# Kernel tuning notes

Hardware: AMD Instinct MI355X
Metric: run time of the kernel (lower is better)

## Reference

```python
"""One layer of a parallel-head-group hybrid decoder trunk.

Inputs:  x (BATCH, SEQ, D_MODEL) float32, mem (BATCH, MEM_LEN, D_MODEL) float32,
         positions (BATCH, SEQ) int32 absolute token positions, plus per-layer weights.
Output:  (BATCH, SEQ, D_MODEL).

Per layer:
  h = h + W_out [ HGRN2 head group (4 heads) || sliding-window GQA head group (8 q heads) ](RMSNorm(h))
  h = h + CrossAttn_4heads(RMSNorm(h), RMSNorm(mem))
  h = h + W_down relu(W_up RMSNorm(h))^2
"""
import jax, jax.numpy as jnp
from jax import lax
import numpy as np

D_MODEL = 1024
BATCH = 16
SEQ = 2048
DEPTH = 1

MEM_LEN = 256
EPS = 1e-6

HG_HEADS = 4
HG_DK = 128
HG_DV = 128
HG_WIDTH = HG_HEADS * HG_DV
HG_KEY_WIDTH = HG_HEADS * HG_DK
HG_CHUNK = 64

SW_HEADS = 8
SW_KV_HEADS = 2
SW_GROUP = SW_HEADS // SW_KV_HEADS
SW_HEAD_DIM = 64
SW_WIDTH = SW_HEADS * SW_HEAD_DIM
WINDOW = 128
SW_BLOCK = 128
ROPE_THETA = 500000.0
ROT_DIM = SW_HEAD_DIM // 4

MIX_WIDTH = HG_WIDTH + SW_WIDTH
IN_SPLITS = (HG_KEY_WIDTH, HG_KEY_WIDTH, HG_WIDTH, HG_WIDTH,
             SW_WIDTH, SW_KV_HEADS * SW_HEAD_DIM, SW_KV_HEADS * SW_HEAD_DIM)
IN_WIDTH = sum(IN_SPLITS)

XA_HEADS = 4
XA_HEAD_DIM = 128
XA_WIDTH = XA_HEADS * XA_HEAD_DIM

D_FF = 4 * D_MODEL


def rms_norm(x, g):
    xf = x.astype(jnp.float32)
    y = xf * lax.rsqrt(jnp.mean(xf * xf, axis=-1, keepdims=True) + EPS)
    return (y * g.astype(jnp.float32)).astype(x.dtype)


def head_rms(t, g):
    return t * lax.rsqrt(jnp.mean(t * t, axis=-1, keepdims=True) + EPS) * g.astype(jnp.float32)


def partial_rope(t, positions):
    half = ROT_DIM // 2
    inv_freq = ROPE_THETA ** (-(jnp.arange(half, dtype=jnp.float32) * 2.0 / ROT_DIM))
    ang = positions.astype(jnp.float32)[..., None] * inv_freq
    cos = jnp.cos(ang)[:, :, None, :]
    sin = jnp.sin(ang)[:, :, None, :]
    x1 = t[..., :half]
    x2 = t[..., half:ROT_DIM]
    return jnp.concatenate([x1 * cos - x2 * sin, x2 * cos + x1 * sin, t[..., ROT_DIM:]], axis=-1)


def hgrn2_group(q, f_logit, i, g, lb, norm_g):
    """HGRN2: S_t = diag(f_t) S_{t-1} + (1 - f_t) i_t^T, o_t = S_t^T q_t, chunkwise.
    q, f_logit: (B, S, HG_HEADS*HG_DK); i, g: (B, S, HG_WIDTH); lb: (HG_KEY_WIDTH,)."""
    B, S, _ = q.shape
    H, C = HG_HEADS, HG_CHUNK
    nc = S // C
    qf = q.astype(jnp.float32).reshape(B, S, H, HG_DK)
    vf = i.astype(jnp.float32).reshape(B, S, H, HG_DV)
    lbh = lb.astype(jnp.float32).reshape(H, HG_DK)
    f = lbh + (1.0 - lbh) * jax.nn.sigmoid(f_logit.astype(jnp.float32).reshape(B, S, H, HG_DK))
    kf = 1.0 - f
    log_f = jnp.log(f)

    def to_chunks(t):
        return t.reshape(B, nc, C, H, t.shape[-1]).transpose(1, 0, 3, 2, 4)

    causal = jnp.tril(jnp.ones((C, C), dtype=bool))[:, :, None]

    def step(state, inp):
        qc, kc, vc, lfc = inp
        b = jnp.cumsum(lfc, axis=2)
        o_inter = jnp.einsum('bhik,bhkv->bhiv', qc * jnp.exp(b), state)
        diff = b[:, :, :, None, :] - b[:, :, None, :, :]
        decay = jnp.exp(jnp.where(causal, diff, -jnp.inf))
        scores = jnp.einsum('bhik,bhjk,bhijk->bhij', qc, kc, decay)
        o_intra = jnp.einsum('bhij,bhjv->bhiv', scores, vc)
        b_last = b[:, :, -1:, :]
        new_state = (jnp.exp(b_last[:, :, 0, :])[..., None] * state
                     + jnp.einsum('bhjk,bhjv->bhkv', kc * jnp.exp(b_last - b), vc))
        return new_state, o_inter + o_intra

    s0 = jnp.zeros((B, H, HG_DK, HG_DV), jnp.float32)
    _, o = lax.scan(step, s0, (to_chunks(qf), to_chunks(kf), to_chunks(vf), to_chunks(log_f)))
    o = o.transpose(1, 0, 3, 2, 4).reshape(B, S, H, HG_DV)
    gate = jax.nn.silu(g.astype(jnp.float32)).reshape(B, S, H, HG_DV)
    return (head_rms(o, norm_g) * gate).reshape(B, S, HG_WIDTH)


def swa_group(q, k, v, positions, q_norm_g, k_norm_g, sinks):
    """Causal sliding-window (WINDOW) GQA with per-head sinks, QK-norm, partial rotary,
    computed over banded blocks: query block n reads key blocks n-1 and n."""
    B, S, _ = q.shape
    nb = S // SW_BLOCK
    qf = partial_rope(head_rms(q.astype(jnp.float32).reshape(B, S, SW_HEADS, SW_HEAD_DIM), q_norm_g), positions)
    kf = partial_rope(head_rms(k.astype(jnp.float32).reshape(B, S, SW_KV_HEADS, SW_HEAD_DIM), k_norm_g), positions)
    vf = v.astype(jnp.float32).reshape(B, S, SW_KV_HEADS, SW_HEAD_DIM)

    qb = qf.reshape(B, nb, SW_BLOCK, SW_KV_HEADS, SW_GROUP, SW_HEAD_DIM)

    def band(t):
        tp = jnp.pad(t, ((0, 0), (SW_BLOCK, 0), (0, 0), (0, 0))).reshape(B, nb + 1, SW_BLOCK, SW_KV_HEADS, SW_HEAD_DIM)
        return jnp.concatenate([tp[:, :-1], tp[:, 1:]], axis=2)

    kw, vw = band(kf), band(vf)
    s = jnp.einsum('bnqhgd,bnkhd->bnhgqk', qb, kw) * (SW_HEAD_DIM ** -0.5)

    qi = jnp.arange(SW_BLOCK)[:, None]
    kj = jnp.arange(2 * SW_BLOCK)[None, :]
    dist = qi + SW_BLOCK - kj
    in_band = (dist >= 0) & (dist < WINDOW)
    blk = jnp.arange(nb)[:, None, None]
    valid = in_band[None] & (blk * SW_BLOCK + kj[None] - SW_BLOCK >= 0)
    s = jnp.where(valid[None, :, None, None], s, -jnp.inf)

    sink = sinks.astype(jnp.float32).reshape(SW_KV_HEADS, SW_GROUP)[None, None, :, :, None, None]
    m = jnp.maximum(jnp.max(s, axis=-1, keepdims=True), sink)
    p = jnp.exp(s - m)
    denom = jnp.sum(p, axis=-1, keepdims=True) + jnp.exp(sink - m)
    o = jnp.einsum('bnhgqk,bnkhd->bnqhgd', p / denom, vw)
    return o.reshape(B, S, SW_WIDTH)


def memory_cross_attention(hn, mn, wq, wkv, q_norm_g, k_norm_g, wo):
    B, S, _ = hn.shape
    M = mn.shape[1]
    q = head_rms((hn @ wq).astype(jnp.float32).reshape(B, S, XA_HEADS, XA_HEAD_DIM), q_norm_g)
    kv = (mn @ wkv).astype(jnp.float32)
    k = head_rms(kv[..., :XA_WIDTH].reshape(B, M, XA_HEADS, XA_HEAD_DIM), k_norm_g)
    v = kv[..., XA_WIDTH:].reshape(B, M, XA_HEADS, XA_HEAD_DIM)
    s = jnp.einsum('bshd,bmhd->bhsm', q, k) * (XA_HEAD_DIM ** -0.5)
    p = jax.nn.softmax(s, axis=-1)
    o = jnp.einsum('bhsm,bmhd->bshd', p, v).reshape(B, S, XA_WIDTH)
    return o.astype(hn.dtype) @ wo


def setup_inputs(seed: int = 0) -> dict:
    key = jax.random.key(seed)
    ks = jax.random.split(key, 24)
    f32 = jnp.float32

    def nrm(k, shape, scale):
        return jax.random.normal(k, shape, f32) * scale

    def gain(k, shape):
        return 1.0 + 0.02 * jax.random.normal(k, shape, f32)

    offs = jax.random.randint(ks[2], (BATCH, 1), 0, 4096, dtype=jnp.int32)
    positions = (offs + jnp.arange(SEQ, dtype=jnp.int32)[None, :]).astype(jnp.int32)
    return {
        "x": nrm(ks[0], (BATCH, SEQ, D_MODEL), 1.0),
        "mem": nrm(ks[1], (BATCH, MEM_LEN, D_MODEL), 1.0),
        "positions": positions,
        "norm1_g": gain(ks[3], (DEPTH, D_MODEL)),
        "w_in": nrm(ks[4], (DEPTH, D_MODEL, IN_WIDTH), D_MODEL ** -0.5),
        "hg_lower_bounds": nrm(ks[5], (DEPTH + 1, HG_KEY_WIDTH), 0.1),
        "hg_norm_g": gain(ks[6], (DEPTH, HG_DV)),
        "sw_q_norm_g": gain(ks[7], (DEPTH, SW_HEAD_DIM)),
        "sw_k_norm_g": gain(ks[8], (DEPTH, SW_HEAD_DIM)),
        "sw_sinks": nrm(ks[9], (DEPTH, SW_HEADS), 0.5),
        "w_out": nrm(ks[10], (DEPTH, MIX_WIDTH, D_MODEL), MIX_WIDTH ** -0.5),
        "norm2_g": gain(ks[11], (DEPTH, D_MODEL)),
        "mem_norm_g": gain(ks[12], (DEPTH, D_MODEL)),
        "xa_wq": nrm(ks[13], (DEPTH, D_MODEL, XA_WIDTH), D_MODEL ** -0.5),
        "xa_wkv": nrm(ks[14], (DEPTH, D_MODEL, 2 * XA_WIDTH), D_MODEL ** -0.5),
        "xa_q_norm_g": gain(ks[15], (DEPTH, XA_HEAD_DIM)),
        "xa_k_norm_g": gain(ks[16], (DEPTH, XA_HEAD_DIM)),
        "xa_wo": nrm(ks[17], (DEPTH, XA_WIDTH, D_MODEL), XA_WIDTH ** -0.5),
        "norm3_g": gain(ks[18], (DEPTH, D_MODEL)),
        "mlp_up": nrm(ks[19], (DEPTH, D_MODEL, D_FF), D_MODEL ** -0.5),
        "mlp_down": nrm(ks[20], (DEPTH, D_FF, D_MODEL), D_FF ** -0.5),
    }


def reference(x, mem, positions, norm1_g, w_in, hg_lower_bounds, hg_norm_g, sw_q_norm_g,
              sw_k_norm_g, sw_sinks, w_out, norm2_g, mem_norm_g, xa_wq, xa_wkv, xa_q_norm_g,
              xa_k_norm_g, xa_wo, norm3_g, mlp_up, mlp_down):
    lb_all = jnp.cumsum(jax.nn.softmax(hg_lower_bounds.astype(jnp.float32), axis=0), axis=0)
    split_points = [int(p) for p in np.cumsum(IN_SPLITS)[:-1]]
    h = x
    for l in range(DEPTH):
        hn = rms_norm(h, norm1_g[l])
        proj = hn @ w_in[l]
        hq, hf, hi, hg, sq, sk, sv = jnp.split(proj, split_points, axis=-1)
        y_hg = hgrn2_group(hq, hf, hi, hg, lb_all[l], hg_norm_g[l])
        y_sw = swa_group(sq, sk, sv, positions, sw_q_norm_g[l], sw_k_norm_g[l], sw_sinks[l])
        mix = jnp.concatenate([y_hg, y_sw], axis=-1).astype(h.dtype) @ w_out[l]
        h = h + mix
        hn = rms_norm(h, norm2_g[l])
        mn = rms_norm(mem, mem_norm_g[l])
        h = h + memory_cross_attention(hn, mn, xa_wq[l], xa_wkv[l], xa_q_norm_g[l], xa_k_norm_g[l], xa_wo[l])
        hn = rms_norm(h, norm3_g[l])
        a = jax.nn.relu(hn @ mlp_up[l])
        h = h + (a * a) @ mlp_down[l]
    return h
```

## Files before the change

### kernel.hip

```cpp
#include <hip/hip_runtime.h>
#include <hip/hip_cooperative_groups.h>
#include <cstdio>
#include <cstdint>
namespace cg = cooperative_groups;

#ifndef DIS_MASK
#define DIS_MASK 0
#endif
#ifndef MK_N_LAUNCHES
#define MK_N_LAUNCHES 1
#endif

#define LAS __attribute__((address_space(3)))
#define GAS __attribute__((address_space(1)))
typedef unsigned short bf16_t;
typedef short bf16x8 __attribute__((ext_vector_type(8)));
typedef float f32x4 __attribute__((ext_vector_type(4)));
typedef unsigned u32x4 __attribute__((ext_vector_type(4)));
typedef unsigned u32x2 __attribute__((ext_vector_type(2)));

constexpr int D = 1024, BATCH = 16, SEQ = 2048, M = BATCH * SEQ, MEMLEN = 256, MM = BATCH * MEMLEN;
constexpr int INW = 2816, FF = 4096;
constexpr float EPS = 1e-6f;

// ... 393 lines not shown
        for (int ai = 0; ai < 2; ++ai)
#pragma unroll
            for (int m = 0; m < 4; ++m) { const int row = row0 + ai * HALF + m * 16; const float rstd = (ACT == 0) ? frsq(ssv[ai][m] * (1.0f / D) + EPS) : 1.0f;
#pragma unroll
                for (int bj = 0; bj < 2; ++bj) { f32x4 a = acc[ai][bj][m][0] * rstd, b = acc[ai][bj][m][1] * rstd;
                    if (ACT == 1) {
#pragma unroll
                        for (int i = 0; i < 4; ++i) { const float x = fmaxf(a[i], 0.f), y = fmaxf(b[i], 0.f); a[i] = x * x; b[i] = y * y; } }
                    *(u32x4*)(O + (size_t)row * ldc + col0 + bj * HALF) = pack8(a, b); }
            }
    }
};
struct EpiAdd {
    const bf16_t* baseb; float* out; const float* sumsq;
    __device__ __forceinline__ void operator()(Acc& acc, const Unit& u, int wr, int wc, int fr, int fq) const {
        asm volatile("" : "+v"(fr), "+v"(fq));
        const int row0 = u.pm * BM + wr * 64 + fr, col0 = u.pn * BM + wc * 32 + 8 * fq;
        u32x4 rw[2][4][2]; float ssv[2][4];
#pragma unroll
        for (int ai = 0; ai < 2; ++ai)
#pragma unroll
            for (int m = 0; m < 4; ++m) { ssv[ai][m] = sumsq[row0 + ai * HALF + m * 16];
#pragma unroll
                for (int bj = 0; bj < 2; ++bj) rw[ai][m][bj] = *(const u32x4*)(baseb + (size_t)(row0 + ai * HALF + m * 16) * D + col0 + bj * HALF); }
        __builtin_amdgcn_sched_barrier(0);
#pragma unroll
        for (int ai = 0; ai < 2; ++ai)
#pragma unroll
            for (int m = 0; m < 4; ++m) { const size_t o_ = (size_t)(row0 + ai * HALF + m * 16) * D + col0; const float r2 = 1.0f / (ssv[ai][m] * (1.0f / D) + EPS);
#pragma unroll
                for (int bj = 0; bj < 2; ++bj) { const u32x4 w = rw[ai][m][bj];
                    const f32x4 h0 = (f32x4){bflo(w.x), bfhi(w.x), bflo(w.y), bfhi(w.y)} + acc[ai][bj][m][0] * r2, h1 = (f32x4){bflo(w.z), bfhi(w.z), bflo(w.w), bfhi(w.w)} + acc[ai][bj][m][1] * r2;
                    *(f32x4*)(out + o_ + bj * HALF) = h0; *(f32x4*)(out + o_ + bj * HALF + 4) = h1; } }
    }
};
}


#define XB_TMO      128
#define XB_XCNT(j)  (256  + 64 * (j))
#define XB_XSUB(j)  (1280 + 64 * (j))
#define XB_XGEN(j)  (2304 + 64 * (j))
#define XB_TOP      3328
#define XB_TOPGEN   3392
#define XB_SPIN_CAP (1u << 18)
__device__ __forceinline__ unsigned xb_ld(unsigned* p)              { return __hip_atomic_load(p, __ATOMIC_RELAXED, __HIP_MEMORY_SCOPE_AGENT); }
__device__ __forceinline__ unsigned xb_add(unsigned* p, unsigned v) { return __hip_atomic_fetch_add(p, v, __ATOMIC_RELAXED, __HIP_MEMORY_SCOPE_AGENT); }
__device__ __forceinline__ unsigned xb_xcc_id() { return (unsigned)__builtin_amdgcn_s_getreg((3 << 11) | 20) & 0xFu; }
#define XB_SPIN(cond, bar) do { unsigned _sp = 0; while (cond) { __builtin_amdgcn_s_sleep(1); \
    if ((++_sp & 255u) == 0u) { if (xb_ld(&(bar)[XB_TMO])) break; if (_sp > XB_SPIN_CAP) { atomicAdd(&(bar)[XB_TMO], 1u); break; } } } } while (0)
struct XcdBarrier { unsigned* bar; unsigned x; volatile LAS unsigned* st; };
__device__ __forceinline__ XcdBarrier xcd_barrier_post(unsigned* bar, volatile LAS unsigned* st) {
    XcdBarrier b; b.bar = bar; b.x = xb_xcc_id(); b.st = st;
    if (threadIdx.x == 0) st[2] = xb_add(&bar[XB_XCNT(b.x)], 1u);
    return b;
}
#define XB_LCNT(j)  (3456 + 64 * (j))
__device__ __forceinline__ void xcc_local_barrier(const XcdBarrier& b, unsigned nloc) {
    asm volatile("s_waitcnt vmcnt(0)" ::: "memory");
    __syncthreads();
    if (threadIdx.x == 0) {
        __builtin_amdgcn_s_waitcnt(0);
        const unsigned old = xb_add(&b.bar[XB_LCNT(b.x)], 1u);
        const unsigned target = (old / nloc + 1u) * nloc;
        XB_SPIN(xb_ld(&b.bar[XB_LCNT(b.x)]) < target, b.bar);
        __builtin_amdgcn_fence(__ATOMIC_ACQUIRE, "agent");
        asm volatile("s_waitcnt vmcnt(0)" ::: "memory");
    }
    __syncthreads();
}
__device__ __forceinline__ void xcd_barrier_complete(unsigned* bar, unsigned x, unsigned& nloc, unsigned& nx) {
    const unsigned G = gridDim.x * gridDim.y * gridDim.z;
    unsigned sum, cnt, mine, sp = 0u;
    for (;;) {
        sum = 0u; cnt = 0u; mine = 0u;
#pragma unroll
        for (unsigned j = 0; j < 16; ++j) { const unsigned c = xb_ld(&bar[XB_XCNT(j)]); sum += c; cnt += (c > 0u) ? 1u : 0u; mine = (j == x) ? c : mine; }
        if (sum == G) break;
        __builtin_amdgcn_s_sleep(1);
        if ((++sp & 255u) == 0u) { if (xb_ld(&bar[XB_TMO])) break; if (sp > XB_SPIN_CAP) { atomicAdd(&bar[XB_TMO], 1u); break; } }
    }
    nloc = mine > 0u ? mine : 1u; nx = cnt > 0u ? cnt : 1u;
}
#define XB_PRE(j)   (3968 + 8 * (j))
__device__ __forceinline__ void pre_arrive(const XcdBarrier& b) {
    asm volatile("s_waitcnt vmcnt(0)" ::: "memory");
    __syncthreads();
    if (threadIdx.x == 0) {
        __builtin_amdgcn_fence(__ATOMIC_RELEASE, "agent");
        asm volatile("s_waitcnt vmcnt(0)" ::: "memory");
        xb_add(&b.bar[XB_PRE(b.x)], 1u);
    }
}
__device__ __forceinline__ void pre_wait(const XcdBarrier& b) {
    if (threadIdx.x == 0) {
        const unsigned G = gridDim.x * gridDim.y * gridDim.z; unsigned sp = 0u;
        for (;;) { unsigned sum = 0u;
#pragma unroll
            for (unsigned j = 0; j < 16; ++j) sum += xb_ld(&b.bar[XB_PRE(j)]);
            if (sum == G) break;
            __builtin_amdgcn_s_sleep(1);
            if ((++sp & 255u) == 0u) { if (xb_ld(&b.bar[XB_TMO])) break; if (sp > XB_SPIN_CAP) { atomicAdd(&b.bar[XB_TMO], 1u); break; } } }
        __builtin_amdgcn_fence(__ATOMIC_ACQUIRE, "agent");
        asm volatile("s_waitcnt vmcnt(0)" ::: "memory");
    }
    __syncthreads();
}
__device__ __forceinline__ void xcd_barrier_arrive(const XcdBarrier& b) {
    asm volatile("s_waitcnt vmcnt(0)" ::: "memory");
    __syncthreads();
    if (threadIdx.x == 0) {
        unsigned* bar = b.bar;
        __builtin_amdgcn_s_waitcnt(0);
        unsigned nloc = b.st[0], nx = b.st[1];
        if (nloc == 0u) { xcd_barrier_complete(bar, b.x, nloc, nx); b.st[0] = nloc; b.st[1] = nx; }
        const unsigned old = xb_add(&bar[XB_XSUB(b.x)], 1u);
        const unsigned gen = old / nloc;
        if (old + 1u == (gen + 1u) * nloc) {
            __builtin_amdgcn_fence(__ATOMIC_RELEASE, "agent");
            asm volatile("s_waitcnt vmcnt(0)" ::: "memory");
            const unsigned og = xb_add(&bar[XB_TOP], 1u);
            const unsigned tg = og / nx;
            if (og + 1u == (tg + 1u) * nx) xb_add(&bar[XB_TOPGEN], 1u);
            else XB_SPIN(xb_ld(&bar[XB_TOPGEN]) == tg, bar);
            xb_add(&bar[XB_XGEN(b.x)], 1u);
            asm volatile("s_waitcnt vmcnt(0)" ::: "memory");
            b.st[5] = 1u;
        } else b.st[5] = 0u;
        b.st[4] = gen;
    }
}
__device__ __forceinline__ void xcd_barrier_wait(const XcdBarrier& b) {
    asm volatile("s_waitcnt vmcnt(0)" ::: "memory");
    __syncthreads();
    if (threadIdx.x == 0) {
        if (b.st[5] == 0u) { const unsigned gen = b.st[4]; XB_SPIN(xb_ld(&b.bar[XB_XGEN(b.x)]) == gen, b.bar); }
        __builtin_amdgcn_fence(__ATOMIC_ACQUIRE, "agent");
        asm volatile("s_waitcnt vmcnt(0)" ::: "memory");
    }
    __syncthreads();
}
__device__ __forceinline__ void xcd_barrier(const XcdBarrier& b) {
    asm volatile("s_waitcnt vmcnt(0)" ::: "memory");
    __syncthreads();
    if (threadIdx.x == 0) {
        unsigned* bar = b.bar;
        __builtin_amdgcn_s_waitcnt(0);
        unsigned nloc = b.st[0], nx = b.st[1];
        if (nloc == 0u) { xcd_barrier_complete(bar, b.x, nloc, nx); b.st[0] = nloc; b.st[1] = nx; }
        const unsigned old = xb_add(&bar[XB_XSUB(b.x)], 1u);
        const unsigned gen = old / nloc;
        if (old + 1u == (gen + 1u) * nloc) {
            __builtin_amdgcn_fence(__ATOMIC_RELEASE, "agent");
            asm volatile("s_waitcnt vmcnt(0)" ::: "memory");
            const unsigned og = xb_add(&bar[XB_TOP], 1u);
            const unsigned tg = og / nx;
            if (og + 1u == (tg + 1u) * nx) xb_add(&bar[XB_TOPGEN], 1u);
            else XB_SPIN(xb_ld(&bar[XB_TOPGEN]) == tg, bar);
            __builtin_amdgcn_fence(__ATOMIC_ACQUIRE, "agent");
            xb_add(&bar[XB_XGEN(b.x)], 1u);
            asm volatile("s_waitcnt vmcnt(0)" ::: "memory");
        } else {
            XB_SPIN(xb_ld(&bar[XB_XGEN(b.x)]) == gen, bar);
            __builtin_amdgcn_fence(__ATOMIC_ACQUIRE, "agent");
            asm volatile("s_waitcnt vmcnt(0)" ::: "memory");
        }
    }
    __syncthreads();
}

struct Args { const void* in[21]; float* out; unsigned char* ws; int ph_lo, ph_hi; };
struct Frame {
    LAS unsigned char* lds; int tid, lane, wave, G, bid;
    const float *x, *mem, *g1, *w_in, *hlb, *hng, *qng, *kng, *sinks, *w_out, *g2, *gm, *wq, *wkv, *xqg, *xkg, *wo, *g3, *wup, *wdn; const int* pos;
    float* out; unsigned char* ws;
};

__device__ __forceinline__ void p0_transpose_item(const float* W, int K, int N, bf16_t* WT, int dest_row0, const float* gain, LAS float* scr, int k0, int n0, int lane) {
    float wv[32];
#pragma unroll
    for (int i = 0; i < 32; ++i) { const int kk = 2 * i + (lane >> 5); wv[i] = W[(size_t)(k0 + kk) * N + n0 + (lane & 31)]; }
    if (gain) {
#pragma unroll
        for (int i = 0; i < 32; ++i) wv[i] *= gain[k0 + 2 * i + (lane >> 5)]; }
#pragma unroll
    for (int i = 0; i < 32; ++i) { const int kk = 2 * i + (lane >> 5); scr[kk * 33 + (lane & 31)] = wv[i]; }
    asm volatile("s_waitcnt lgkmcnt(0)" ::: "memory");
    const int c = lane & 7;
#pragma unroll
    for (int j = 0; j < 4; ++j) { const int n = (lane >> 3) + 8 * j; const LAS float* s = scr + (8 * c) * 33 + n;
        u32x4 o; o.x = pk2(s[0 * 33], s[1 * 33]); o.y = pk2(s[2 * 33], s[3 * 33]); o.z = pk2(s[4 * 33], s[5 * 33]); o.w = pk2(s[6 * 33], s[7 * 33]);
        *(u32x4*)(WT + (size_t)(dest_row0 + n) * K + k0 + 8 * c) = o; }
    asm volatile("s_waitcnt lgkmcnt(0)" ::: "memory");
}
__device__ __forceinline__ int win_dest(int c) {
    if (c < 512) return 256 * (c >> 7) + (c & 127);
    if (c < 1024) { const int cc = c - 512; return 256 * (cc >> 7) + 128 + (cc & 127); }
    if (c < 2048) return c;
    const int base = (c < 2560) ? 2048 + 256 * ((c - 2048) >> 8) : 2560;
    const int L = (c < 2560) ? ((c - 2048) & 255) : (c - 2560);
    const int wc = L >> 6, bj = (L & 63) >> 5;
    return base + 128 * bj + 32 * wc + (L & 31);
}
template <int NR> __device__ __forceinline__ void rms_rows_to_bf16(const float* x, const float* g, bf16_t* o, int row0, int rstride, int nrows, int lane) {
    f32x4 v[NR][4];
#pragma unroll
    for (int r = 0; r < NR; ++r) { const int rr = (row0 + r * rstride < nrows) ? row0 + r * rstride : row0; const f32x4* xr = (const f32x4*)(x + (size_t)rr * D) + lane;
#pragma unroll
        for (int j = 0; j < 4; ++j) v[r][j] = xr[64 * j]; }
    __builtin_amdgcn_sched_barrier(0);
    const f32x4* gr = (const f32x4*)g + lane;
    f32x4 gg[4];
#pragma unroll
    for (int j = 0; j < 4; ++j) gg[j] = gr[64 * j];
#pragma unroll
    for (int r = 0; r < NR; ++r) { float s = 0.f;
#pragma unroll
        for (int j = 0; j < 4; ++j) s += (v[r][j].x * v[r][j].x + v[r][j].y * v[r][j].y) + (v[r][j].z * v[r][j].z + v[r][j].w * v[r][j].w);
        const float rstd = 1.f / sqrtf(wave_sum(s) * (1.f / D) + EPS);
        if (row0 + r * rstride >= nrows) continue;
        u32x2* o8 = (u32x2*)(o + (size_t)(row0 + r * rstride) * D) + lane;
#pragma unroll
        for (int j = 0; j < 4; ++j) { u32x2 w; w.x = pk2(v[r][j].x * rstd * gg[j].x, v[r][j].y * rstd * gg[j].y); w.y = pk2(v[r][j].z * rstd * gg[j].z, v[r][j].w * rstd * gg[j].w); o8[64 * j] = w; } }
}
constexpr int I_IN = 16 * 88, I_KV = 16 * 32, I_OUT = 16 * 32, I_Q = 16 * 16, I_O = 8 * 32, I_UP = 16 * 128, I_DN = 64 * 32;
constexpr int ITEMS_EARLY = I_IN + I_KV, ITEMS_ALL = ITEMS_EARLY + I_OUT + I_Q + I_O + I_UP + I_DN;
__device__ __forceinline__ void transpose_items(Frame& F, int it0, int it1, int gw, int NGW) {
    LAS float* scr = (LAS float*)(F.lds + F.wave * 16384);
    bf16_t* Win_t = (bf16_t*)(F.ws + WS_WIN); bf16_t* Wout_t = (bf16_t*)(F.ws + WS_WOUT); bf16_t* Wq_t = (bf16_t*)(F.ws + WS_WQ); bf16_t* Wkv_t = (bf16_t*)(F.ws + WS_WKV);
    bf16_t* Wo_t = (bf16_t*)(F.ws + WS_WO); bf16_t* Wup_t = (bf16_t*)(F.ws + WS_WUP); bf16_t* Wdn_t = (bf16_t*)(F.ws + WS_WDN);
    for (int it = it0 + gw; it < it1; it += NGW) {
        int r = it;
        if (r < I_IN) { const int kb = r / 88, nb = r % 88; p0_transpose_item(F.w_in, D, INW, Win_t, win_dest(32 * nb), nullptr, scr, 64 * kb, 32 * nb, F.lane); continue; } r -= I_IN;
        if (r < I_KV) { const int kb = r / 32, nb = r % 32; p0_transpose_item(F.wkv, D, D, Wkv_t, 32 * nb, nullptr, scr, 64 * kb, 32 * nb, F.lane); continue; } r -= I_KV;
        if (r < I_OUT) { const int kb = r / 32, nb = r % 32; p0_transpose_item(F.w_out, D, D, Wout_t, 32 * nb, nullptr, scr, 64 * kb, 32 * nb, F.lane); continue; } r -= I_OUT;
        if (r < I_Q) { const int kb = r / 16, nb = r % 16; p0_transpose_item(F.wq, D, 512, Wq_t, 32 * nb, F.g2, scr, 64 * kb, 32 * nb, F.lane); continue; } r -= I_Q;
        if (r < I_O) { const int kb = r / 32, nb = r % 32; p0_transpose_item(F.wo, 512, D, Wo_t, 32 * nb, nullptr, scr, 64 * kb, 32 * nb, F.lane); continue; } r -= I_O;
        if (r < I_UP) { const int kb = r / 128, nb = r % 128; p0_transpose_item(F.wup, D, FF, Wup_t, 32 * nb, F.g3, scr, 64 * kb, 32 * nb, F.lane); continue; } r -= I_UP;
        { const int kb = r / 32, nb = r % 32; p0_transpose_item(F.wdn, FF, D, Wdn_t, 32 * nb, nullptr, scr, 64 * kb, 32 * nb, F.lane); }
    }
}
__device__ __forceinline__ void p0_main(Frame& F, int wb, int nw, bool all) {
    const int gw = wb * 8 + F.wave, NGW = nw * 8;
    transpose_items(F, 0, all ? ITEMS_ALL : I_IN, gw, NGW);
    bf16_t* HN1 = (bf16_t*)(F.ws + WS_HN1); bf16_t* MN = (bf16_t*)(F.ws + WS_MN);
    for (int m = gw; m < M; m += 4 * NGW) rms_rows_to_bf16<4>(F.x, F.g1, HN1, m, NGW, M, F.lane);
    if (all) for (int m = gw; m < MM; m += 2 * NGW) rms_rows_to_bf16<2>(F.mem, F.gm, MN, m, NGW, MM, F.lane);
    for (int e = wb * 512 + F.tid; e < 2 * 65536; e += nw * 512) ((float*)(F.ws + WS_SS2))[e] = 0.f;
    float* rope = (float*)(F.ws + WS_ROPE);
    for (int e = wb * 512 + F.tid; e < M * 8; e += nw * 512) { const int row = e >> 3, j = e & 7;
        const double inv_rev = (double)exp2f(-(float)j * (0.125f * 18.931568569324174f)) * 0.15915494309189535;
        const double rev = (double)F.pos[row] * inv_rev; const float fr = (float)(rev - rint(rev));
        rope[row * 16 + j] = __builtin_amdgcn_cosf(fr); rope[row * 16 + 8 + j] = __builtin_amdgcn_sinf(fr); }
    if (wb == 0) { float* LB = (float*)(F.ws + WS_LB); for (int k = F.tid; k < 512; k += 512) LB[k] = 1.0f / (1.0f + expf(F.hlb[512 + k] - F.hlb[k])); }
}

__device__ __forceinline__ void hgrn_simple(Frame& F, int b, int h) {
    LAS float* qs = (LAS float*)F.lds; LAS float* ks = qs + 64 * 128; LAS float* vs = ks + 64 * 128; LAS float* op = vs + 64 * 128;
    const bf16_t* QT = (const bf16_t*)(F.ws + WS_QT); const bf16_t* KT = (const bf16_t*)(F.ws + WS_KT); const bf16_t* V = (const bf16_t*)(F.ws + WS_V); const bf16_t* SG = (const bf16_t*)(F.ws + WS_SG);
    const float* ELAST = (const float*)(F.ws + WS_ELAST); bf16_t* MIX = (bf16_t*)(F.ws + WS_MIX);
    const int v = F.tid & 127, kg = F.tid >> 7;
    float S[32];
#pragma unroll
    for (int i = 0; i < 32; ++i) S[i] = 0.f;
    for (int c = 0; c < 32; ++c) {
        const int row0 = b * SEQ + c * 64;
        __syncthreads();
        for (int e = F.tid; e < 64 * 128; e += 512) { const int t = e >> 7, k = e & 127; const size_t o = (size_t)(row0 + t) * 512 + h * 128 + k;
            qs[e] = bf2f(QT[o]); ks[e] = bf2f(KT[o]); vs[e] = bf2f(V[o]); }
        __syncthreads();
        for (int tg = 0; tg < 4; ++tg) {
            for (int tt = 0; tt < 16; ++tt) { const int t = tg * 16 + tt; const float vv = vs[t * 128 + v]; float ao = 0.f;
#pragma unroll
                for (int kk = 0; kk < 32; ++kk) { S[kk] += ks[t * 128 + 32 * kg + kk] * vv; ao += S[kk] * qs[t * 128 + 32 * kg + kk]; }
                op[(kg * 16 + tt) * 128 + v] = ao; }
            __syncthreads();
#pragma unroll
            for (int rr = 0; rr < 2; ++rr) { const int tt = F.wave * 2 + rr, row = row0 + tg * 16 + tt;
                float o0 = 0.f, o1 = 0.f;
#pragma unroll
                for (int g = 0; g < 4; ++g) { o0 += op[(g * 16 + tt) * 128 + F.lane]; o1 += op[(g * 16 + tt) * 128 + F.lane + 64]; }
                const float rstd = 1.0f / sqrtf(wave_sum(o0 * o0 + o1 * o1) * (1.0f / 128.0f) + EPS);
                const size_t so = (size_t)row * 512 + h * 128;
                MIX[(size_t)row * 1024 + h * 128 + F.lane] = (bf16_t)f2bf(o0 * rstd * F.hng[F.lane] * bf2f(SG[so + F.lane]));
                MIX[(size_t)row * 1024 + h * 128 + F.lane + 64] = (bf16_t)f2bf(o1 * rstd * F.hng[F.lane + 64] * bf2f(SG[so + F.lane + 64])); }
            __syncthreads();
        }
        const float* el = ELAST + (size_t)(row0 >> 6) * 512 + h * 128 + 32 * kg;
#pragma unroll
        for (int kk = 0; kk < 32; ++kk) S[kk] *= el[kk];
    }
}
__device__ __forceinline__ void swa_simple(Frame& F, int row, int hq) {
    const bf16_t* SQ = (const bf16_t*)(F.ws + WS_SQ); const bf16_t* SK = (const bf16_t*)(F.ws + WS_SK); const bf16_t* SV = (const bf16_t*)(F.ws + WS_SV); bf16_t* MIX = (bf16_t*)(F.ws + WS_MIX);
    const int t = row & (SEQ - 1), kvh = hq >> 2, lane = F.lane;
    const float q = bf2f(SQ[(size_t)row * 512 + hq * 64 + lane]);
    const int nk = (t + 1 < 128) ? t + 1 : 128; const int r0 = row - nk + 1;
    float s0 = -INFINITY, s1 = -INFINITY;
    for (int j = 0; j < nk; ++j) { const float d = wave_sum(q * bf2f(SK[(size_t)(r0 + j) * 128 + kvh * 64 + lane]));
        if (lane == (j & 63)) { if (j < 64) s0 = d; else s1 = d; } }
    const float sink = F.sinks[hq] * 1.4426950408889634f;
    const float mx = fmaxf(wave_max(fmaxf(s0, s1)), sink);
    const float p0 = exp2f(s0 - mx), p1 = exp2f(s1 - mx);
    const float den = wave_sum(p0 + p1) + exp2f(sink - mx);
    float o = 0.f;
    for (int j = 0; j < nk; ++j) { const float p = __shfl(j < 64 ? p0 : p1, j & 63); o += p * bf2f(SV[(size_t)(r0 + j) * 128 + kvh * 64 + lane]); }
    MIX[(size_t)row * 1024 + 512 + hq * 64 + lane] = (bf16_t)f2bf(o / den);
}
__device__ __forceinline__ void kn_item(Frame& F, int item) {
    const bf16_t* KVM = (const bf16_t*)(F.ws + WS_KVM); bf16_t* KN = (bf16_t*)(F.ws + WS_KN);
    const int r = item >> 2, h = item & 3, lane = F.lane;
    const unsigned w = *(const unsigned*)(KVM + (size_t)r * 1024 + h * 128 + 2 * lane);
    const float a = bflo(w), b = bfhi(w);
    const float rstd = 1.0f / sqrtf(wave_sum(a * a + b * b) * (1.0f / 128.0f) + EPS);
    *(unsigned*)(KN + (size_t)r * 512 + h * 128 + 2 * lane) = pk2(a * rstd * F.xkg[2 * lane], b * rstd * F.xkg[2 * lane + 1]);
}
__device__ __forceinline__ void kn_items(Frame& F, int it0, int stride) {
    const bf16_t* KVM = (const bf16_t*)(F.ws + WS_KVM); bf16_t* KN = (bf16_t*)(F.ws + WS_KN);
    const int lane = F.lane; const float g0 = F.xkg[2 * lane], g1 = F.xkg[2 * lane + 1];
    for (int it = it0; it < MM * 4; it += 4 * stride) {
        unsigned w[4];
#pragma unroll
        for (int j = 0; j < 4; ++j) { const int item = it + j * stride; w[j] = (item < MM * 4) ? *(const unsigned*)(KVM + (size_t)(item >> 2) * 1024 + (item & 3) * 128 + 2 * lane) : 0u; }
        __builtin_amdgcn_sched_barrier(0);
#pragma unroll
        for (int j = 0; j < 4; ++j) { const int item = it + j * stride; const float a = bflo(w[j]), b = bfhi(w[j]);
            const float rstd = 1.0f / sqrtf(wave_sum(a * a + b * b) * (1.0f / 128.0f) + EPS);
            if (item < MM * 4) *(unsigned*)(KN + (size_t)(item >> 2) * 512 + (item & 3) * 128 + 2 * lane) = pk2(a * rstd * g0, b * rstd * g1); }
    }
}
__device__ __forceinline__ void xattn_simple(Frame& F, int row, int h) {
    const bf16_t* QX = (const bf16_t*)(F.ws + WS_QX); const bf16_t* KN = (const bf16_t*)(F.ws + WS_KN); const bf16_t* KVM = (const bf16_t*)(F.ws + WS_KVM); bf16_t* XO = (bf16_t*)(F.ws + WS_XO);
    const int b = row >> 11, lane = F.lane;
    const unsigned qw = *(const unsigned*)(QX + (size_t)row * 512 + h * 128 + 2 * lane);
    float q0 = bflo(qw), q1 = bfhi(qw);
    const float rstd = 1.0f / sqrtf(wave_sum(q0 * q0 + q1 * q1) * (1.0f / 128.0f) + EPS) * 0.08838834764831845f;
    q0 *= rstd * F.xqg[2 * lane]; q1 *= rstd * F.xqg[2 * lane + 1];
// ... 311 lines not shown
        };
        auto hgrn_finalize = [&](int cc, int tb2) __attribute__((always_inline)) {
            const int vb = w - 4; const size_t row0 = rbase + 64 * cc;
            bf16_t* mxb = MIX + row0 * 1024 + colh + 32 * vb;
            const LAS float* rq = rowsq + (cc & 1) * 256; const LAS unsigned char* sb_ = stg + (cc & 1) * 20480 + tb2 * 2560;
#pragma unroll
            for (int j = 0; j < 2; ++j) { const int idx = lane + 64 * j, row = idx >> 2, c8 = idx & 3, t = 32 * tb2 + row;
                const u32x4 sg = sgp[tb2][j];
                const float rstd = frsq(((rq[t] + rq[64 + t]) + (rq[128 + t] + rq[192 + t])) * (1.0f / 128.0f) + EPS);
                const u32x4 a = *(const LAS u32x4*)(sb_ + row * 80 + c8 * 16);
                u32x4 ov; ov.x = cvtpk(bflo(a.x) * rstd * bflo(sg.x), bfhi(a.x) * rstd * bfhi(sg.x)); ov.y = cvtpk(bflo(a.y) * rstd * bflo(sg.y), bfhi(a.y) * rstd * bfhi(sg.y));
                ov.z = cvtpk(bflo(a.z) * rstd * bflo(sg.z), bfhi(a.z) * rstd * bfhi(sg.z)); ov.w = cvtpk(bflo(a.w) * rstd * bflo(sg.w), bfhi(a.w) * rstd * bfhi(sg.w));
                *(u32x4*)(mxb + (unsigned)(t * 1024 + 8 * c8)) = ov; }
        };
        for (int c = 0; c < 32; ++c) {
            const LAS unsigned char* Qi = img + (c & 1) * 49152; const LAS unsigned char* Ki = Qi + 16384;
            u32x4 tmp[12]; f32x4 etmp = {0.f, 0.f, 0.f, 0.f};
            const size_t nrow0 = rbase + 64 * ((c + 1 < 32) ? c + 1 : c);
            const unsigned ploff = (unsigned)(ht >> 4) * 512u + 8u * (unsigned)(ht & 15);
#pragma unroll
            for (int i = 0; i < 12; ++i) { const int tensor = i >> 2;
                const bf16_t* tb_ = (tensor == 0 ? QT : tensor == 1 ? KT : V) + nrow0 * 512 + colh + (i & 3) * 8192;
                tmp[i] = *(const u32x4*)(tb_ + ploff); }
            if (ht < 32) etmp = *(const f32x4*)(ELAST + (nrow0 >> 6) * 512 + colh + (unsigned)(4 * ht));
            if (c > 0) hgrn_finalize(c - 1, 0);
            hgrn_sgload(c, 0);
            if (w < 7) {
                f32x16 acc;
#pragma unroll
                for (int r = 0; r < 16; ++r) acc[r] = 0.f;
#pragma unroll
                for (int kh = 0; kh < 2; ++kh) {
                    bf16x8 kfr[4], qfr[4];
#pragma unroll
                    for (int kq = 0; kq < 4; ++kq) { const int ks = 4 * kh + kq; const unsigned o_ = ((ks & 1) ? rbo : rbe) + 512 * (ks >> 1); kfr[kq] = *(const LAS bf16x8*)(Ki + 8192 * sb + o_); qfr[kq] = *(const LAS bf16x8*)(Qi + 8192 * tb + o_); }
                    __builtin_amdgcn_sched_barrier(0);
#pragma unroll
                    for (int kq = 0; kq < 4; ++kq) acc = MFMA32(kfr[kq], qfr[kq], acc);
                    __builtin_amdgcn_sched_barrier(0);
                }
                if (sb == tb) {
#pragma unroll
                    for (int r = 0; r < 16; ++r) { const int sl = (r & 3) + 8 * (r >> 2) + 4 * hi; if (sl > r32) acc[r] = 0.f; } }
                *(LAS bf16x8*)(pfrag + (tile * 2 + 0) * 1024 + lane * 16) = pack_step(acc, 0);
                *(LAS bf16x8*)(pfrag + (tile * 2 + 1) * 1024 + lane * 16) = pack_step(acc, 1);
            }
            HG_BAR();
            if (c + 1 < 32) {
                LAS unsigned char* dst = img + ((c + 1) & 1) * 49152;
#pragma unroll
                for (int i = 0; i < 12; ++i) { const int tensor = i >> 2, rem = ht + 256 * (i & 3), r = rem >> 4, ch = rem & 15;
                    *(LAS u32x4*)(dst + tensor * 16384 + offa<2048>(r, ch)) = tmp[i]; }
                if (ht < 32) *(LAS f32x4*)(elds + ((c + 1) & 1) * 128 + 4 * ht) = etmp;
            }
            if (c > 0) hgrn_finalize(c - 1, 1);
            hgrn_sgload(c, 1);
            HG_BAR();
        }
        hgrn_finalize(31, 0); hgrn_finalize(31, 1);
    }
}

constexpr int NPHASE = 9;
__global__ void __launch_bounds__(512, 2) layer_fwd(Args args) {
    extern __shared__ __attribute__((aligned(16))) unsigned char lds_raw[];
    Frame F;
    F.lds = (LAS unsigned char*)lds_raw; F.tid = threadIdx.x; F.lane = F.tid & 63; F.wave = __builtin_amdgcn_readfirstlane(F.tid >> 6); F.G = gridDim.x; F.bid = blockIdx.x;
    F.x = (const float*)args.in[0]; F.mem = (const float*)args.in[1]; F.pos = (const int*)args.in[2]; F.g1 = (const float*)args.in[3]; F.w_in = (const float*)args.in[4];
    F.hlb = (const float*)args.in[5]; F.hng = (const float*)args.in[6]; F.qng = (const float*)args.in[7]; F.kng = (const float*)args.in[8]; F.sinks = (const float*)args.in[9];
    F.w_out = (const float*)args.in[10]; F.g2 = (const float*)args.in[11]; F.gm = (const float*)args.in[12]; F.wq = (const float*)args.in[13]; F.wkv = (const float*)args.in[14];
    F.xqg = (const float*)args.in[15]; F.xkg = (const float*)args.in[16]; F.wo = (const float*)args.in[17]; F.g3 = (const float*)args.in[18]; F.wup = (const float*)args.in[19]; F.wdn = (const float*)args.in[20];
    F.out = args.out; F.ws = args.ws;
    unsigned char* ws = args.ws;
    const int lo = args.ph_lo, hi = args.ph_hi;
#ifndef PH_MASK
#define PH_MASK 0x1ff
#endif
#define IN(k) (((PH_MASK >> (k)) & 1) && lo <= (k) && (k) < hi)
#ifndef GSYNC_SEAM
#define GSYNC_SEAM 0
#endif
    if (F.tid < 64) ((LAS unsigned*)(F.lds + LDSCTL_OFF))[F.tid] = 0u;
    __syncthreads();
    XcdBarrier xbar = xcd_barrier_post((unsigned*)(ws + WS_CTL) + 4096, (volatile LAS unsigned*)(F.lds + LDSCTL_OFF) + 8);
    int vb_ = F.bid; bool xl_ok = false;
#define LSEAM(k) do { if (IN(k) && IN((k) + 1)) { if (xl_ok) xcc_local_barrier(xbar, (unsigned)(F.G >> 3)); else xcd_barrier(xbar); } } while (0)
#define SEAM(k) do { if (IN(k) && IN((k) + 1)) { if ((k) == GSYNC_SEAM) cg::this_grid().sync(); else xcd_barrier(xbar); } } while (0)
    float* ss2 = (float*)(ws + WS_SS2); float* ss3 = (float*)(ws + WS_SS3);

#ifndef DUP_MASK
#define DUP_MASK 0
#endif
#define NREP(k) (1 + ((DUP_MASK >> (k)) & 1))
    const bool hsplit = F.G >= 128;
    pg8::EpiP1 EP1{(bf16_t*)(ws + WS_QT), (bf16_t*)(ws + WS_KT), (bf16_t*)(ws + WS_V), (bf16_t*)(ws + WS_SG), (bf16_t*)(ws + WS_SQ), (bf16_t*)(ws + WS_SK), (bf16_t*)(ws + WS_SV), (bf16_t*)(ws + WS_KVM),
                   (float*)(ws + WS_ELAST), (const float*)(ws + WS_LB), F.qng, F.kng, (const float*)(ws + WS_ROPE)};
    if (IN(0)) {
        if (!hsplit) p0_main(F, F.bid, F.G, true);
        else {
            const int gw = F.bid * 8 + F.wave, NGW = F.G * 8;
            transpose_items(F, I_IN, I_IN + I_KV, gw, NGW);
            for (int m = gw; m < MM; m += 2 * NGW) rms_rows_to_bf16<2>(F.mem, F.gm, (bf16_t*)(ws + WS_MN), m, NGW, MM, F.lane);
            pre_arrive(xbar);
            if (F.bid >= F.G - 64) {
                pre_wait(xbar);
                pg8::Sched S; S.A0 = (const char*)(ws + WS_HN1); S.B0 = (const char*)(ws + WS_WIN); S.A1 = (const char*)(ws + WS_MN); S.B1 = (const char*)(ws + WS_WKV);
                S.nM0 = M / 256; S.nN0 = 1; S.n0 = 0; S.n1 = (MM / 256) * 4; S.G = 64; S.c = F.bid - (F.G - 64); S.tstep = (size_t)256 * D * 2; S.nrep = 1;
                pg8::gemm_phase<pg8::EpiP1, true, true>(F.lds, D, S, EP1);
            } else p0_main(F, F.bid, F.G - 64, false);
        }
    }
    SEAM(0);
    if (IN(1)) {
        pg8::Sched S; S.A0 = (const char*)(ws + WS_HN1); S.B0 = (const char*)(ws + WS_WIN); S.A1 = (const char*)(ws + WS_MN); S.B1 = (const char*)(ws + WS_WKV);
        S.nM0 = M / 256; S.nN0 = hsplit ? 8 : INW / 256; S.n0 = S.nM0 * S.nN0; S.n1 = hsplit ? 0 : (MM / 256) * 4; S.G = F.G; S.c = F.bid; S.tstep = (size_t)256 * D * 2; S.nrep = 1;
        pg8::gemm_phase<pg8::EpiP1, true, true>(F.lds, D, S, EP1);
    }
    SEAM(1);
    if (IN(2)) {
        if (hsplit) {
            if (F.bid < 64) { xcd_barrier_arrive(xbar); hgrn_mfma(F, F.bid >> 2, F.bid & 3); xcd_barrier_wait(xbar); }
            else {
                pg8::Sched S; S.A0 = (const char*)(ws + WS_HN1); S.B0 = (const char*)(ws + WS_WIN); S.A1 = (const char*)(ws + WS_MN); S.B1 = (const char*)(ws + WS_WKV);
                S.nM0 = M / 256; S.nN0 = INW / 256 - 8; S.pnoff = 8; S.n0 = S.nM0 * S.nN0; S.n1 = 0; S.G = F.G - 64; S.c = F.bid - 64; S.tstep = (size_t)256 * D * 2; S.nrep = 1;
                pg8::gemm_phase<pg8::EpiP1, true, true>(F.lds, D, S, EP1);
                __syncthreads();
                const int nu = S.n0 + S.n1, rem = nu % S.G, nlt = (rem == 0) ? S.G : S.G - rem, lt0 = (rem == 0) ? 0 : rem;
                if (S.c >= lt0) transpose_items(F, ITEMS_EARLY, ITEMS_ALL, (S.c - lt0) * 8 + F.wave, nlt * 8);
                kn_items(F, (F.bid - 64) * 8 + F.wave, (F.G - 64) * 8);
                xcd_barrier(xbar);
            }
            for (int u = F.bid; u < 512; u += F.G) swa_unit(F, u);
        } else {
            for (int u = F.bid; u < 64; u += F.G) hgrn_mfma(F, (u & 63) >> 2, u & 3);
            __syncthreads();
            for (int u = F.bid; u < 512; u += F.G) swa_unit(F, u & 511);
        }
    }
    SEAM(2);
    {
        volatile LAS unsigned* st_ = (volatile LAS unsigned*)(F.lds + LDSCTL_OFF) + 8;
        if (F.tid == 0) { unsigned ok = ((F.G & 7) == 0) ? 1u : 0u; const unsigned per = (unsigned)(F.G >> 3);
            for (unsigned j = 0; j < 16; ++j) { const unsigned c_ = xb_ld(&xbar.bar[XB_XCNT(j)]); if (c_ != (j < 8 ? per : 0u)) ok = 0u; }
            st_[3] = ok; }
        __syncthreads();
        xl_ok = st_[3] != 0u;
        if (xl_ok) vb_ = (int)xbar.x + 8 * (int)st_[2];
    }
    if (IN(3)) {
        pg8::Sched S; S.A0 = (const char*)(ws + WS_MIX); S.B0 = (const char*)(ws + WS_WOUT); S.A1 = S.A0; S.B1 = S.B0;
        S.nM0 = M / 256; S.nN0 = 4; S.n0 = S.nM0 * 4; S.n1 = 0; S.G = F.G; S.c = vb_; S.tstep = (size_t)256 * D * 2; S.nrep = NREP(3);
        pg8::EpiRes<false> E{F.x, nullptr, (bf16_t*)(ws + WS_HB), ss2};
        pg8::gemm_phase<pg8::EpiRes<false>, true, true>(F.lds, D, S, E);
    }
    LSEAM(3);
    if (IN(4)) {
        if (F.G < 128) for (int it = F.bid * 8 + F.wave; it < MM * 4; it += F.G * 8) kn_item(F, it);
        pg8::Sched S; S.A0 = (const char*)(ws + WS_HB); S.B0 = (const char*)(ws + WS_WQ); S.A1 = S.A0; S.B1 = S.B0;
        S.nM0 = M / 256; S.nN0 = 2; S.n0 = S.nM0 * 2; S.n1 = 0; S.G = F.G; S.c = vb_; S.tstep = (size_t)256 * D * 2; S.nrep = NREP(4);
        pg8::EpiScale<0> E{(bf16_t*)(ws + WS_QX), 512, ss2};
        pg8::gemm_phase<pg8::EpiScale<0>, true, true>(F.lds, D, S, E);
    }
    LSEAM(4);
    if (IN(5)) {
        for (int pr = xl_ok ? ((vb_ & 7) * (F.G >> 3) + (vb_ >> 3)) : F.bid; pr < 256; pr += F.G) xattn_pair(F, pr);
    }
    LSEAM(5);
    if (IN(6)) {
        pg8::Sched S; S.A0 = (const char*)(ws + WS_XO); S.B0 = (const char*)(ws + WS_WO); S.A1 = S.A0; S.B1 = S.B0;
        S.nM0 = M / 256; S.nN0 = 4; S.n0 = S.nM0 * 4; S.n1 = 0; S.G = F.G; S.c = vb_; S.tstep = (size_t)256 * 512 * 2; S.nrep = NREP(6);
        pg8::EpiRes<true> E{nullptr, (const bf16_t*)(ws + WS_HB), (bf16_t*)(ws + WS_HB), ss3};
        pg8::gemm_phase<pg8::EpiRes<true>, true, true>(F.lds, 512, S, E);
    }
    LSEAM(6);
    if (IN(7)) {
        pg8::Sched S; S.A0 = (const char*)(ws + WS_HB); S.B0 = (const char*)(ws + WS_WUP); S.A1 = S.A0; S.B1 = S.B0;
        S.nM0 = M / 256; S.nN0 = 16; S.n0 = S.nM0 * 16; S.n1 = 0; S.G = F.G; S.c = vb_; S.tstep = (size_t)256 * D * 2; S.nrep = NREP(7);
        pg8::EpiScale<1> E{(bf16_t*)(ws + WS_ACT), FF, ss3};
        pg8::gemm_phase<pg8::EpiScale<1>, true, true>(F.lds, D, S, E);
    }
    LSEAM(7);
    if (IN(8)) {
        pg8::Sched S; S.A0 = (const char*)(ws + WS_ACT); S.B0 = (const char*)(ws + WS_WDN); S.A1 = S.A0; S.B1 = S.B0;
        S.nM0 = M / 256; S.nN0 = 4; S.n0 = S.nM0 * 4; S.n1 = 0; S.G = F.G; S.c = vb_; S.tstep = (size_t)256 * FF * 2; S.nrep = NREP(8);
        pg8::EpiAdd E{(const bf16_t*)(ws + WS_HB), F.out, ss3};
        pg8::gemm_phase<pg8::EpiAdd, true, true>(F.lds, FF, S, E);
    }
#undef IN
#undef SEAM
}

extern "C" void kernel_launch(void* const* d_in, const int* in_sizes, int n_in, void* d_out, int out_size, void* d_ws, size_t ws_size, hipStream_t stream) {
    static int grid = 0;
    if (grid == 0) {
        if (n_in != 21 || in_sizes[0] != M * D || out_size != M * D || ws_size < WS_END) { fprintf(stderr, "kernel_launch: unexpected shapes (n_in %d, ws %zu)\n", n_in, ws_size); grid = -1; return; }
        int dev = 0, cus = 0, per_cu = 0;
        (void)hipGetDevice(&dev); (void)hipDeviceGetAttribute(&cus, hipDeviceAttributeMultiprocessorCount, dev);
        (void)hipFuncSetAttribute((const void*)layer_fwd, hipFuncAttributeMaxDynamicSharedMemorySize, LDS_BYTES);
        (void)hipOccupancyMaxActiveBlocksPerMultiprocessor(&per_cu, (const void*)layer_fwd, 512, LDS_BYTES);
        if (per_cu < 1) per_cu = 1;
        if (per_cu > 1) per_cu = 1;
        grid = cus * per_cu; (void)hipGetLastError();
    }
    if (grid < 0) return;
    (void)hipMemsetAsync((char*)d_ws + WS_CTL, 0, CTL_ZERO_BYTES, stream);
    Args a{};
    for (int i = 0; i < 21; ++i) a.in[i] = d_in[i];
    a.out = (float*)d_out; a.ws = (unsigned char*)d_ws;
#if MK_N_LAUNCHES == 1
    a.ph_lo = 0; a.ph_hi = NPHASE;
    void* kargs[] = {&a};
    hipError_t e = hipLaunchCooperativeKernel((const void*)layer_fwd, dim3(grid), dim3(512), kargs, LDS_BYTES, stream);
    if (e != hipSuccess) fprintf(stderr, "cooperative launch failed: %s (grid %d)\n", hipGetErrorString(e), grid);
#else
    for (int p = 0; p < NPHASE; ++p) { a.ph_lo = p; a.ph_hi = p + 1; hipLaunchKernelGGL(layer_fwd, dim3(grid), dim3(512), LDS_BYTES, stream, a); }
#endif
}
```

Before: 1.036 ms.

## Zero barrier words in-kernel, simplify prologue, and defer kn_items past SWA

Drops the separate hipMemsetAsync of the control words in the single-launch path. Block 0 now zeroes the barrier words before the cooperative grid.sync at seam 0, and the XCD barrier is posted after that sync. The split prologue, where 64 blocks ran the mem KV GEMM behind a pre-barrier, is replaced by a uniform prologue across all blocks. The KV GEMM tiles move into the phase-2 GEMM schedule, and kn_items is moved after the SWA units. This removes one extra launch/memset and a barrier, but phase 2 may become more imbalanced.

```diff
diff --git a/kernel.hip b/kernel.hip
--- a/kernel.hip
+++ b/kernel.hip
@@ -499,30 +499,6 @@
     }
     nloc = mine > 0u ? mine : 1u; nx = cnt > 0u ? cnt : 1u;
 }
-#define XB_PRE(j)   (3968 + 8 * (j))
-__device__ __forceinline__ void pre_arrive(const XcdBarrier& b) {
-    asm volatile("s_waitcnt vmcnt(0)" ::: "memory");
-    __syncthreads();
-    if (threadIdx.x == 0) {
-        __builtin_amdgcn_fence(__ATOMIC_RELEASE, "agent");
-        asm volatile("s_waitcnt vmcnt(0)" ::: "memory");
-        xb_add(&b.bar[XB_PRE(b.x)], 1u);
-    }
-}
-__device__ __forceinline__ void pre_wait(const XcdBarrier& b) {
-    if (threadIdx.x == 0) {
-        const unsigned G = gridDim.x * gridDim.y * gridDim.z; unsigned sp = 0u;
-        for (;;) { unsigned sum = 0u;
-#pragma unroll
-            for (unsigned j = 0; j < 16; ++j) sum += xb_ld(&b.bar[XB_PRE(j)]);
-            if (sum == G) break;
-            __builtin_amdgcn_s_sleep(1);
-            if ((++sp & 255u) == 0u) { if (xb_ld(&b.bar[XB_TMO])) break; if (sp > XB_SPIN_CAP) { atomicAdd(&b.bar[XB_TMO], 1u); break; } } }
-        __builtin_amdgcn_fence(__ATOMIC_ACQUIRE, "agent");
-        asm volatile("s_waitcnt vmcnt(0)" ::: "memory");
-    }
-    __syncthreads();
-}
 __device__ __forceinline__ void xcd_barrier_arrive(const XcdBarrier& b) {
     asm volatile("s_waitcnt vmcnt(0)" ::: "memory");
     __syncthreads();
@@ -657,19 +633,19 @@
         { const int kb = r / 32, nb = r % 32; p0_transpose_item(F.wdn, FF, D, Wdn_t, 32 * nb, nullptr, scr, 64 * kb, 32 * nb, F.lane); }
     }
 }
-__device__ __forceinline__ void p0_main(Frame& F, int wb, int nw, bool all) {
-    const int gw = wb * 8 + F.wave, NGW = nw * 8;
-    transpose_items(F, 0, all ? ITEMS_ALL : I_IN, gw, NGW);
+__device__ __forceinline__ void p0_prologue(Frame& F) {
+    const int gw = F.bid * 8 + F.wave, NGW = F.G * 8;
+    transpose_items(F, 0, (F.G >= 128) ? ITEMS_EARLY : ITEMS_ALL, gw, NGW);
     bf16_t* HN1 = (bf16_t*)(F.ws + WS_HN1); bf16_t* MN = (bf16_t*)(F.ws + WS_MN);
-    for (int m = gw; m < M; m += 4 * NGW) rms_rows_to_bf16<4>(F.x, F.g1, HN1, m, NGW, M, F.lane);
-    if (all) for (int m = gw; m < MM; m += 2 * NGW) rms_rows_to_bf16<2>(F.mem, F.gm, MN, m, NGW, MM, F.lane);
-    for (int e = wb * 512 + F.tid; e < 2 * 65536; e += nw * 512) ((float*)(F.ws + WS_SS2))[e] = 0.f;
+    for (int m = gw; m < M; m += 8 * NGW) rms_rows_to_bf16<8>(F.x, F.g1, HN1, m, NGW, M, F.lane);
+    for (int m = gw; m < MM; m += 2 * NGW) rms_rows_to_bf16<2>(F.mem, F.gm, MN, m, NGW, MM, F.lane);
+    for (int e = F.bid * 512 + F.tid; e < 2 * 65536; e += F.G * 512) ((float*)(F.ws + WS_SS2))[e] = 0.f;
     float* rope = (float*)(F.ws + WS_ROPE);
-    for (int e = wb * 512 + F.tid; e < M * 8; e += nw * 512) { const int row = e >> 3, j = e & 7;
+    for (int e = F.bid * 512 + F.tid; e < M * 8; e += F.G * 512) { const int row = e >> 3, j = e & 7;
         const double inv_rev = (double)exp2f(-(float)j * (0.125f * 18.931568569324174f)) * 0.15915494309189535;
         const double rev = (double)F.pos[row] * inv_rev; const float fr = (float)(rev - rint(rev));
         rope[row * 16 + j] = __builtin_amdgcn_cosf(fr); rope[row * 16 + 8 + j] = __builtin_amdgcn_sinf(fr); }
-    if (wb == 0) { float* LB = (float*)(F.ws + WS_LB); for (int k = F.tid; k < 512; k += 512) LB[k] = 1.0f / (1.0f + expf(F.hlb[512 + k] - F.hlb[k])); }
+    if (F.bid == 0) { float* LB = (float*)(F.ws + WS_LB); for (int k = F.tid; k < 512; k += 512) LB[k] = 1.0f / (1.0f + expf(F.hlb[512 + k] - F.hlb[k])); }
 }
 
 __device__ __forceinline__ void hgrn_simple(Frame& F, int b, int h) {
@@ -1147,7 +1123,15 @@
 #endif
     if (F.tid < 64) ((LAS unsigned*)(F.lds + LDSCTL_OFF))[F.tid] = 0u;
     __syncthreads();
+#if MK_N_LAUNCHES == 1
+    static_assert(GSYNC_SEAM == 0, "the in-kernel reset of the barrier words relies on seam 0 being the cooperative-groups grid.sync()");
+    if (F.bid == 0) { unsigned* bz = (unsigned*)(ws + WS_CTL) + 4096;
+#pragma unroll
+        for (int i = 0; i < 8; ++i) bz[F.tid + 512 * i] = 0u; }
+    XcdBarrier xbar; xbar.bar = (unsigned*)(ws + WS_CTL) + 4096; xbar.x = xb_xcc_id(); xbar.st = (volatile LAS unsigned*)(F.lds + LDSCTL_OFF) + 8;
+#else
     XcdBarrier xbar = xcd_barrier_post((unsigned*)(ws + WS_CTL) + 4096, (volatile LAS unsigned*)(F.lds + LDSCTL_OFF) + 8);
+#endif
     int vb_ = F.bid; bool xl_ok = false;
 #define LSEAM(k) do { if (IN(k) && IN((k) + 1)) { if (xl_ok) xcc_local_barrier(xbar, (unsigned)(F.G >> 3)); else xcd_barrier(xbar); } } while (0)
 #define SEAM(k) do { if (IN(k) && IN((k) + 1)) { if ((k) == GSYNC_SEAM) cg::this_grid().sync(); else xcd_barrier(xbar); } } while (0)
@@ -1157,25 +1141,14 @@
 #define DUP_MASK 0
 #endif
 #define NREP(k) (1 + ((DUP_MASK >> (k)) & 1))
+    if (IN(0)) { for (int rep = 0; rep < NREP(0); ++rep) p0_prologue(F); }
+    SEAM(0);
+#if MK_N_LAUNCHES == 1
+    xbar = xcd_barrier_post(xbar.bar, xbar.st);
+#endif
     const bool hsplit = F.G >= 128;
     pg8::EpiP1 EP1{(bf16_t*)(ws + WS_QT), (bf16_t*)(ws + WS_KT), (bf16_t*)(ws + WS_V), (bf16_t*)(ws + WS_SG), (bf16_t*)(ws + WS_SQ), (bf16_t*)(ws + WS_SK), (bf16_t*)(ws + WS_SV), (bf16_t*)(ws + WS_KVM),
                    (float*)(ws + WS_ELAST), (const float*)(ws + WS_LB), F.qng, F.kng, (const float*)(ws + WS_ROPE)};
-    if (IN(0)) {
-        if (!hsplit) p0_main(F, F.bid, F.G, true);
-        else {
-            const int gw = F.bid * 8 + F.wave, NGW = F.G * 8;
-            transpose_items(F, I_IN, I_IN + I_KV, gw, NGW);
-            for (int m = gw; m < MM; m += 2 * NGW) rms_rows_to_bf16<2>(F.mem, F.gm, (bf16_t*)(ws + WS_MN), m, NGW, MM, F.lane);
-            pre_arrive(xbar);
-            if (F.bid >= F.G - 64) {
-                pre_wait(xbar);
-                pg8::Sched S; S.A0 = (const char*)(ws + WS_HN1); S.B0 = (const char*)(ws + WS_WIN); S.A1 = (const char*)(ws + WS_MN); S.B1 = (const char*)(ws + WS_WKV);
-                S.nM0 = M / 256; S.nN0 = 1; S.n0 = 0; S.n1 = (MM / 256) * 4; S.G = 64; S.c = F.bid - (F.G - 64); S.tstep = (size_t)256 * D * 2; S.nrep = 1;
-                pg8::gemm_phase<pg8::EpiP1, true, true>(F.lds, D, S, EP1);
-            } else p0_main(F, F.bid, F.G - 64, false);
-        }
-    }
-    SEAM(0);
     if (IN(1)) {
         pg8::Sched S; S.A0 = (const char*)(ws + WS_HN1); S.B0 = (const char*)(ws + WS_WIN); S.A1 = (const char*)(ws + WS_MN); S.B1 = (const char*)(ws + WS_WKV);
         S.nM0 = M / 256; S.nN0 = hsplit ? 8 : INW / 256; S.n0 = S.nM0 * S.nN0; S.n1 = hsplit ? 0 : (MM / 256) * 4; S.G = F.G; S.c = F.bid; S.tstep = (size_t)256 * D * 2; S.nrep = 1;
@@ -1187,15 +1160,16 @@
             if (F.bid < 64) { xcd_barrier_arrive(xbar); hgrn_mfma(F, F.bid >> 2, F.bid & 3); xcd_barrier_wait(xbar); }
             else {
                 pg8::Sched S; S.A0 = (const char*)(ws + WS_HN1); S.B0 = (const char*)(ws + WS_WIN); S.A1 = (const char*)(ws + WS_MN); S.B1 = (const char*)(ws + WS_WKV);
-                S.nM0 = M / 256; S.nN0 = INW / 256 - 8; S.pnoff = 8; S.n0 = S.nM0 * S.nN0; S.n1 = 0; S.G = F.G - 64; S.c = F.bid - 64; S.tstep = (size_t)256 * D * 2; S.nrep = 1;
+                S.nM0 = M / 256; S.nN0 = INW / 256 - 8; S.pnoff = 8; S.n0 = S.nM0 * S.nN0; S.n1 = (MM / 256) * 4; S.G = F.G - 64; S.c = F.bid - 64; S.tstep = (size_t)256 * D * 2; S.nrep = 1;
                 pg8::gemm_phase<pg8::EpiP1, true, true>(F.lds, D, S, EP1);
                 __syncthreads();
                 const int nu = S.n0 + S.n1, rem = nu % S.G, nlt = (rem == 0) ? S.G : S.G - rem, lt0 = (rem == 0) ? 0 : rem;
                 if (S.c >= lt0) transpose_items(F, ITEMS_EARLY, ITEMS_ALL, (S.c - lt0) * 8 + F.wave, nlt * 8);
-                kn_items(F, (F.bid - 64) * 8 + F.wave, (F.G - 64) * 8);
                 xcd_barrier(xbar);
             }
             for (int u = F.bid; u < 512; u += F.G) swa_unit(F, u);
+            __syncthreads();
+            if (F.bid >= 64) kn_items(F, (F.bid - 64) * 8 + F.wave, (F.G - 64) * 8);
         } else {
             for (int u = F.bid; u < 64; u += F.G) hgrn_mfma(F, (u & 63) >> 2, u & 3);
             __syncthreads();
@@ -1268,7 +1242,9 @@
         grid = cus * per_cu; (void)hipGetLastError();
     }
     if (grid < 0) return;
+#if MK_N_LAUNCHES != 1
     (void)hipMemsetAsync((char*)d_ws + WS_CTL, 0, CTL_ZERO_BYTES, stream);
+#endif
     Args a{};
     for (int i = 0; i < 21; ++i) a.in[i] = d_in[i];
     a.out = (float*)d_out; a.ws = (unsigned char*)d_ws;
```

Result: faster. 1.009 ms (-2.6%).
